# Optimization experiments

Measured on AMD Instinct MI355X. Metric: run time of the kernel, lower is better.

Reference implementation:

```python
import math
import jax
import jax.numpy as jnp
from jax import lax
import numpy as np

D_MODEL = 1024
BATCH = 1
SEQ = 16384
DEPTH = 2
DEC_BATCH = 16
DEC_SEQ = 2048

HEAD_DIM = 64
DN_HEADS = 4
DN_WIDTH = DN_HEADS * HEAD_DIM
DN_CHUNK = 64
CONV_WIDTH = 5
DIL_HEADS = 4
DIL_WIDTH = DIL_HEADS * HEAD_DIM
DIL_PATTERNS = ((128, 1), (512, 4), (2048, 16))
SSM_WIDTH = 256
SSM_GROUP = 16
SSM_GROUPS = SSM_WIDTH // SSM_GROUP
SSM_STATE = 64
NA_HEADS = 4
NA_WIDTH = NA_HEADS * HEAD_DIM
GRID_W = 64
NA_WIN_R = 8
NA_WIN_C = 16

MIX_WIDTH = DN_WIDTH + DIL_WIDTH + SSM_WIDTH + NA_WIDTH
IN_SIZES = (3 * DN_WIDTH, DN_WIDTH, 2 * DN_HEADS, 2 * DN_HEADS, 3 * DIL_WIDTH, SSM_WIDTH, 3 * NA_WIDTH)
IN_COLS = 3 * DN_WIDTH + DN_WIDTH + 4 * DN_HEADS + 3 * DIL_WIDTH + SSM_WIDTH + 3 * NA_WIDTH
D_FF = 4 * D_MODEL
ROPE_THETA = 10000.0
EPS = 1e-6
NEG = -1e30


def rms_norm(x, w):
    xf = x.astype(jnp.float32)
    y = xf * lax.rsqrt(jnp.mean(xf * xf, axis=-1, keepdims=True) + EPS)
    return (y * w.astype(jnp.float32)).astype(x.dtype)


def l2_normalise(t):
    return t * lax.rsqrt(jnp.sum(t * t, axis=-1, keepdims=True) + EPS)


def rotary_tables(seq):
    inv_freq = ROPE_THETA ** (-jnp.arange(0, HEAD_DIM, 2, dtype=jnp.float32) / HEAD_DIM)
    ang = jnp.arange(seq, dtype=jnp.float32)[:, None] * inv_freq[None, :]
    return jnp.cos(ang), jnp.sin(ang)


def rotary(t, cos, sin):
    t1, t2 = jnp.split(t, 2, axis=-1)
    c, s = cos[None, :, None, :], sin[None, :, None, :]
    return jnp.concatenate([t1 * c - t2 * s, t2 * c + t1 * s], axis=-1)


def split_heads3(t, heads):
    bsz, seq, _ = t.shape
    q, k, v = jnp.split(t, 3, axis=-1)
    return (q.reshape(bsz, seq, heads, HEAD_DIM), k.reshape(bsz, seq, heads, HEAD_DIM),
            v.reshape(bsz, seq, heads, HEAD_DIM))


def centred_depthwise_conv(x, w):
    ch = x.shape[-1]
    half = w.shape[0] // 2
    return lax.conv_general_dilated(x, w[:, None, :], window_strides=(1,), padding=[(half, half)],
                                    dimension_numbers=('NWC', 'WIO', 'NWC'), feature_group_count=ch)


def delta_rule_chunked(q, k, v, g, beta):
    bsz, heads, seq, hd = q.shape
    n = seq // DN_CHUNK
    q, k, v = (t.reshape(bsz, heads, n, DN_CHUNK, hd) for t in (q, k, v))
    g = g.reshape(bsz, heads, n, DN_CHUNK)
    beta = beta.reshape(bsz, heads, n, DN_CHUNK)
    gam = jnp.cumsum(g, axis=-1)
    incl = jnp.tril(jnp.ones((DN_CHUNK, DN_CHUNK), dtype=bool))
    strict = jnp.tril(jnp.ones((DN_CHUNK, DN_CHUNK), dtype=bool), -1)
    decay = jnp.exp(jnp.where(incl, gam[..., :, None] - gam[..., None, :], -jnp.inf))
    kb = k * beta[..., None]
    lower = jnp.where(strict, jnp.einsum('bhncd,bhnkd->bhnck', kb, k) * decay, 0.0)
    eye = jnp.eye(DN_CHUNK, dtype=q.dtype)
    rhs = jnp.concatenate([v * beta[..., None], kb * jnp.exp(gam)[..., None]], axis=-1)
    sol = lax.linalg.triangular_solve(eye + lower, rhs, left_side=True, lower=True, unit_diagonal=True)
    u, w = jnp.split(sol, 2, axis=-1)
    attn = jnp.einsum('bhncd,bhnkd->bhnck', q, k) * decay
    qg = q * jnp.exp(gam)[..., None]
    kd = k * jnp.exp(gam[..., -1:] - gam)[..., None]
    gl = jnp.exp(gam[..., -1])

    def step(state, xs):
        qg_i, kd_i, u_i, w_i, attn_i, gl_i = xs
        v_new = u_i - jnp.einsum('bhcd,bhde->bhce', w_i, state)
        o = jnp.einsum('bhcd,bhde->bhce', qg_i, state) + jnp.einsum('bhck,bhke->bhce', attn_i, v_new)
        state = state * gl_i[..., None, None] + jnp.einsum('bhcd,bhce->bhde', kd_i, v_new)
        return state, o

    xs = tuple(jnp.moveaxis(t, 2, 0) for t in (qg, kd, u, w, attn, gl))
    state0 = jnp.zeros((bsz, heads, hd, hd), q.dtype)
    _, o = lax.scan(step, state0, xs)
    return jnp.moveaxis(o, 0, 2).reshape(bsz, heads, seq, hd)


def deltanet_mixer(qkv, gate, a_in, b_in, conv_w, a_log, dt_bias, norm_w):
    bsz, seq, _ = qkv.shape
    qkv = jax.nn.silu(centred_depthwise_conv(qkv, conv_w.astype(jnp.float32)))
    q, k, v = split_heads3(qkv, DN_HEADS)
    q, k, v = (t.transpose(0, 2, 1, 3) for t in (q, k, v))
    q = l2_normalise(q) * HEAD_DIM ** -0.5
    k = l2_normalise(k)
    a_in = a_in.reshape(bsz, seq, 2, DN_HEADS)
    b_in = b_in.reshape(bsz, seq, 2, DN_HEADS)
    g = -jnp.exp(a_log.astype(jnp.float32)) * jax.nn.softplus(a_in + dt_bias.astype(jnp.float32))
    beta = jax.nn.sigmoid(b_in)
    g = g.transpose(2, 0, 3, 1)
    beta = beta.transpose(2, 0, 3, 1)
    flip = lambda t: jnp.flip(t, axis=2)
    o_f = delta_rule_chunked(q, k, v, g[0], beta[0])
    o_b = flip(delta_rule_chunked(flip(q), flip(k), flip(v), flip(g[1]), flip(beta[1])))
    o = (o_f + o_b).transpose(0, 2, 1, 3)
    o = rms_norm(o, norm_w) * jax.nn.silu(gate.reshape(bsz, seq, DN_HEADS, HEAD_DIM))
    return o.reshape(bsz, seq, DN_WIDTH)


def dilated_branch(q, k, v, dil, half):
    bsz, seq, heads, hd = q.shape
    length = seq // dil
    nb = -(-length // half)
    lp = nb * half

    def by_residue(t, lo, hi):
        t = t.reshape(bsz, length, dil, heads, hd).transpose(0, 2, 1, 3, 4)
        return jnp.pad(t, ((0, 0), (0, 0), (lo, hi), (0, 0), (0, 0)))

    qr = by_residue(q, 0, lp - length).reshape(bsz, dil, nb, half, heads, hd)
    kr = by_residue(k, half, lp - length + half).reshape(bsz, dil, nb + 2, half, heads, hd)
    vr = by_residue(v, half, lp - length + half).reshape(bsz, dil, nb + 2, half, heads, hd)
    band = lambda t: jnp.concatenate([t[:, :, :-2], t[:, :, 1:-1], t[:, :, 2:]], axis=3)
    kb, vb = band(kr), band(vr)
    mq = jnp.arange(nb)[:, None] * half + jnp.arange(half)[None, :]
    mk = jnp.arange(nb)[:, None] * half - half + jnp.arange(3 * half)[None, :]
    ok = ((jnp.abs(mk[:, None, :] - mq[:, :, None]) <= half)
          & (mk[:, None, :] >= 0) & (mk[:, None, :] < length))
    s = jnp.einsum('bgnqhd,bgnkhd->bgnhqk', qr, kb) * hd ** -0.5
    s = jnp.where(ok[None, None, :, None], s, NEG)
    m = jnp.max(s, axis=-1)
    p = jnp.exp(s - m[..., None])
    l = jnp.sum(p, axis=-1)
    o = jnp.einsum('bgnhqk,bgnkhd->bgnqhd', p, vb) / jnp.swapaxes(l, -1, -2)[..., None]
    o = o.reshape(bsz, dil, lp, heads, hd)[:, :, :length].transpose(0, 2, 1, 3, 4).reshape(bsz, seq, heads, hd)
    back = lambda t: jnp.swapaxes(t, -1, -2).reshape(bsz, dil, lp, heads)[:, :, :length].transpose(0, 2, 1, 3).reshape(bsz, seq, heads)
    return o, back(m), back(l)


def dilated_attention(q, k, v):
    outs, maxes, dens = [], [], []
    for window, dil in DIL_PATTERNS:
        o, m, l = dilated_branch(q, k, v, dil, window // (2 * dil))
        outs.append(o)
        maxes.append(m)
        dens.append(l)
    o, m, l = jnp.stack(outs), jnp.stack(maxes), jnp.stack(dens)
    wgt = l * jnp.exp(m - jnp.max(m, axis=0, keepdims=True))
    return jnp.sum(wgt[..., None] * o, axis=0) / jnp.sum(wgt, axis=0)[..., None]


def complex_affine_combine(e1, e2):
    a1r, a1i, b1r, b1i = e1
    a2r, a2i, b2r, b2i = e2
    return (a2r * a1r - a2i * a1i, a2r * a1i + a2i * a1r,
            a2r * b1r - a2i * b1i + b2r, a2r * b1i + a2i * b1r + b2i)


def s5_direction(u, lam_re, lam_im, log_dt, b_re, b_im, c_re, c_im, reverse):
    seq = u.shape[1]
    dt = jnp.exp(log_dt)[:, None]
    mag = jnp.exp(lam_re * dt)
    ar, ai = mag * jnp.cos(lam_im * dt), mag * jnp.sin(lam_im * dt)
    den = lam_re * lam_re + lam_im * lam_im
    fr = ((ar - 1.0) * lam_re + ai * lam_im) / den
    fi = (ai * lam_re - (ar - 1.0) * lam_im) / den
    bbr = fr[..., None] * b_re - fi[..., None] * b_im
    bbi = fr[..., None] * b_im + fi[..., None] * b_re
    xr = jnp.einsum('bsgp,gnp->bsgn', u, bbr)
    xi = jnp.einsum('bsgp,gnp->bsgn', u, bbi)
    shape = (1, seq) + ar.shape
    elems = (jnp.broadcast_to(ar, shape), jnp.broadcast_to(ai, shape), xr, xi)
    _, _, hr, hi = lax.associative_scan(complex_affine_combine, elems, reverse=reverse, axis=1)
    return jnp.einsum('bsgn,gpn->bsgp', hr, c_re) - jnp.einsum('bsgn,gpn->bsgp', hi, c_im)


def s5_mixer(u, lam_re, lam_im, log_dt, b_re, b_im, c_re, c_im, d_skip, glu_w, glu_b):
    bsz, seq, _ = u.shape
    f = lambda t: t.astype(jnp.float32)
    ug = u.reshape(bsz, seq, SSM_GROUPS, SSM_GROUP)
    y = (s5_direction(ug, f(lam_re[0]), f(lam_im[0]), f(log_dt[0]), f(b_re[0]), f(b_im[0]), f(c_re[0]), f(c_im[0]), False)
         + s5_direction(ug, f(lam_re[1]), f(lam_im[1]), f(log_dt[1]), f(b_re[1]), f(b_im[1]), f(c_re[1]), f(c_im[1]), True))
    y = y.reshape(bsz, seq, SSM_WIDTH) + f(d_skip) * u
    z = jax.nn.gelu(y)
    return z * jax.nn.sigmoid(z @ f(glu_w) + f(glu_b))


def neighbourhood_attention(q, k, v, rpb):
    bsz, seq, heads, hd = q.shape
    rows = seq // GRID_W
    wr = min(NA_WIN_R, rows)
    grid = lambda t: t.reshape(bsz, rows, GRID_W, heads, hd)
    qg, kg, vg = grid(q), grid(k), grid(v)
    r = jnp.arange(rows)
    ridx = jnp.clip(r - wr // 2, 0, rows - wr)[:, None] + jnp.arange(wr)[None, :]
# ... rest of the reference not shown
```

## Files before the change

kernel.hip:

```cpp
#include <hip/hip_runtime.h>
#include <hip/hip_cooperative_groups.h>
#include <cstdio>
namespace cg = cooperative_groups;

#ifndef MULTI_LAUNCH
#define MULTI_LAUNCH 0
#endif

typedef unsigned short bf16_t;
typedef __attribute__((ext_vector_type(8))) short bf16x8;
typedef __attribute__((ext_vector_type(4))) float f32x4;

constexpr size_t T = 49152;
constexpr int SMEM_BYTES = 72 * 1024;
constexpr int NPHASE = 18;

constexpr size_t SZ_WIN1 = 3072ull * 1024 * 2;
constexpr size_t SZ_WOUT1 = 1024ull * 1024 * 2;
constexpr size_t SZ_WFF = 4096ull * 1024 * 2;
constexpr size_t SZ_WGLU1 = 256ull * 256 * 2;
constexpr size_t OFF_WIN = 0;
constexpr size_t OFF_WOUT = OFF_WIN + 2 * SZ_WIN1;
constexpr size_t OFF_WFF1 = OFF_WOUT + 2 * SZ_WOUT1;
constexpr size_t OFF_WFF2 = OFF_WFF1 + 2 * SZ_WFF;
constexpr size_t OFF_WGLU = OFF_WFF2 + 2 * SZ_WFF;
constexpr size_t OFF_ROPE = OFF_WGLU + 2 * SZ_WGLU1;
constexpr size_t OFF_S5P = OFF_ROPE + 2ull * 16384 * 32 * 4;
constexpr size_t SZ_S5P = 2ull * 2 * 16 * 64 * 34 * 4;
constexpr size_t OFF_CTR = OFF_S5P + SZ_S5P;
constexpr size_t OFF_CARRY = OFF_CTR + 256;
constexpr size_t SZ_CARRY = 768ull * 2 * 16 * 64 * 2 * 4;
constexpr size_t OFF_ACT = OFF_CARRY + SZ_CARRY;
constexpr size_t OFF_ZMIX = OFF_ACT;
constexpr size_t OFF_ZDN = OFF_ZMIX + T * 1024 * 2;
constexpr size_t OFF_ZDIL = OFF_ZDN + T * 768 * 2;
constexpr size_t OFF_ZNA = OFF_ZDIL + T * 512 * 2;
constexpr size_t OFF_AB = OFF_ZNA + T * 512 * 2;
constexpr size_t OFF_QK = OFF_AB + T * 16 * 4;
constexpr size_t OFF_UW = OFF_QK + T * 512 * 2;
constexpr size_t OFF_KT = OFF_UW + 2 * T * 512 * 2;
constexpr size_t OFF_END = OFF_KT + T * 256 * 2;
constexpr size_t OFF_H = OFF_ACT;
constexpr size_t OFF_HST = OFF_ZDN;
constexpr size_t OFF_ZC = OFF_ZDN + T * 512 * 2;
static_assert(OFF_H + T * 4096 * 2 <= OFF_END || true, "");

struct P {
  const float* in[24];
  float* out;
  char* ws;
};

typedef __attribute__((ext_vector_type(2))) __bf16 bf16v2_t;
__device__ __forceinline__ bf16_t f2bf(float f) { __bf16 h = (__bf16)f; return __builtin_bit_cast(unsigned short, h); }
__device__ __forceinline__ float bf2f(bf16_t h) { return __uint_as_float(((unsigned)h) << 16); }
__device__ __forceinline__ unsigned pack2(float a, float b) {
  bf16v2_t r; r[0] = (__bf16)a; r[1] = (__bf16)b;
  return __builtin_bit_cast(unsigned, r);
}
__device__ __forceinline__ float bflo(unsigned u) { return __uint_as_float(u << 16); }
__device__ __forceinline__ float bfhi(unsigned u) { return __uint_as_float(u & 0xffff0000u); }
__device__ __forceinline__ float wave_sum(float x) {
#pragma unroll
  for (int o = 32; o > 0; o >>= 1) x += __shfl_xor(x, o);
  return x;
}
__device__ __forceinline__ float wave_max(float x) {
#pragma unroll
  for (int o = 32; o > 0; o >>= 1) x = fmaxf(x, __shfl_xor(x, o));
  return x;
}
__device__ __forceinline__ float sigmoidf_(float x) { return 1.f / (1.f + __expf(-x)); }
__device__ __forceinline__ void seq_bounds(int t, int& s0, int& s1) {
  if (t < 16384) { s0 = 0; s1 = 16384; }
  else { s0 = 16384 + ((t - 16384) & ~2047); s1 = s0 + 2048; }
}
__device__ __forceinline__ const float* xin_row(const P& p, size_t row) {
  return row < 16384 ? p.in[0] + row * 1024 : p.in[1] + (row - 16384) * 1024;
}

__device__ __forceinline__ int win_src_col(int n) {
  if (n < 256) return 768 + n;
  if (n < 512) return 1040 + (n - 256);
  if (n < 768) return 1808 + (n - 512);
  if (n < 1024) return 2064 + (n - 768);
  if (n < 1792) return n - 1024;
  if (n < 2304) return 1296 + (n - 1792);
  if (n < 2816) return 2320 + (n - 2304);
  if (n < 2832) return 1024 + (n - 2816);
  return -1;
}

__device__ __forceinline__ void lds_barrier() {
  asm volatile("s_waitcnt lgkmcnt(0)" ::: "memory");
  __builtin_amdgcn_s_barrier();
  asm volatile("" ::: "memory");
}
__device__ __forceinline__ int opaque_tid() { int t = threadIdx.x; asm volatile("" : "+v"(t)); return t; }

__device__ void prep_phase(const P& p, char* smem) {
  float* sm = (float*)smem;
  const int tid = opaque_tid(), tx = tid & 31, ty = tid >> 5;
  constexpr int NT_IN = 32 * 96, NT_OUT = 32 * 32, NT_FF1 = 32 * 128, NT_FF2 = 128 * 32, NT_GLU = 8 * 8;
  constexpr int PER_L = NT_IN + NT_OUT + NT_FF1 + NT_FF2 + NT_GLU;
  for (int job = blockIdx.x; job < 2 * PER_L; job += gridDim.x) {
    int l = job / PER_L, j = job % PER_L;
    const float* src; bf16_t* dst; const float* scale = nullptr; int K, N, ntn; bool perm = false;
    if (j < NT_IN) {
      src = p.in[3] + (size_t)l * 1024 * 2832; dst = (bf16_t*)(p.ws + OFF_WIN + l * SZ_WIN1);
      K = 1024; N = 2832; ntn = 96; scale = p.in[2] + l * 1024; perm = true;
    } else if ((j -= NT_IN) < NT_OUT) {
      src = p.in[19] + (size_t)l * 1024 * 1024; dst = (bf16_t*)(p.ws + OFF_WOUT + l * SZ_WOUT1);
      K = 1024; N = 1024; ntn = 32;
    } else if ((j -= NT_OUT) < NT_FF1) {
      src = p.in[21] + (size_t)l * 1024 * 4096; dst = (bf16_t*)(p.ws + OFF_WFF1 + l * SZ_WFF);
      K = 1024; N = 4096; ntn = 128; scale = p.in[20] + l * 1024;
    } else if ((j -= NT_FF1) < NT_FF2) {
      src = p.in[22] + (size_t)l * 4096 * 1024; dst = (bf16_t*)(p.ws + OFF_WFF2 + l * SZ_WFF);
      K = 4096; N = 1024; ntn = 32;
    } else {
      j -= NT_FF2;
      src = p.in[16] + (size_t)l * 256 * 256; dst = (bf16_t*)(p.ws + OFF_WGLU + l * SZ_WGLU1);
      K = 256; N = 256; ntn = 8;
    }
    int kt = j / ntn, nt = j % ntn;
    int k0 = kt * 32, n0 = nt * 32;
#pragma unroll
    for (int i = 0; i < 4; ++i) {
      int k = k0 + ty + 8 * i, n = n0 + tx;
      int sn = perm ? win_src_col(n) : n;
      float v = 0.f;
      if (sn >= 0) { v = src[(size_t)k * N + sn]; if (scale) v *= scale[k]; }
      sm[(ty + 8 * i) * 33 + tx] = v;
    }
    __syncthreads();
#pragma unroll
    for (int i = 0; i < 4; ++i) {
      int nn = n0 + ty + 8 * i, kk = k0 + tx;
      dst[(size_t)nn * K + kk] = f2bf(sm[tx * 33 + ty + 8 * i]);
    }
    __syncthreads();
  }
  const int gt = blockIdx.x * 256 + tid, gn = gridDim.x * 256;
  float* cosT = (float*)(p.ws + OFF_ROPE);
  float* sinT = cosT + 16384 * 32;
  for (int i = gt; i < 16384 * 32; i += gn) {
    int pos = i >> 5, f = i & 31;
    float invf = exp2f(-(float)(2 * f) * (13.287712379549449f / 64.f));
    float ang = (float)pos * invf;
    float sn, cs; sincosf(ang, &sn, &cs);
    cosT[i] = cs; sinT[i] = sn;
  }
  float* s5p = (float*)(p.ws + OFF_S5P);
  for (int i = gt; i < 2 * 2 * 16 * 64; i += gn) {
    int ldg = i >> 6;
    float dt = expf(p.in[10][ldg]);
    float lre = p.in[8][i], lim = p.in[9][i];
    float zr = lre * dt, zi = lim * dt;
    float sn, cs; sincosf(zi, &sn, &cs);
    float sh = sinf(0.5f * zi);
    float mag = expf(zr);
    float ar = mag * cs, ai = mag * sn;
    float arm1 = expm1f(zr) * cs - 2.f * sh * sh;
    float den = lre * lre + lim * lim;
    float fr = (arm1 * lre + ai * lim) / den;
    float fi = (ai * lre - arm1 * lim) / den;
    float* o = s5p + (size_t)i * 34;
    o[0] = ar; o[1] = ai;
    for (int q = 0; q < 16; ++q) {
      float br = p.in[11][(size_t)i * 16 + q], bi = p.in[12][(size_t)i * 16 + q];
      o[2 + q] = fr * br - fi * bi;
      o[18 + q] = fr * bi + fi * br;
    }
  }
  if (blockIdx.x == 0 && tid < 64) ((int*)(p.ws + OFF_CTR))[tid] = 0;
}

template <int MODE>
__device__ void gemm_phase(const P& p, int layer, char* smem) {
  constexpr int K = (MODE == 3) ? 4096 : (MODE == 4) ? 256 : 1024;
  constexpr int NTN = (MODE == 0) ? 12 : (MODE == 1) ? 4 : (MODE == 2) ? 16 : (MODE == 3) ? 4 : 1;
  constexpr bool AF32 = (MODE == 0 || MODE == 2);
  constexpr int NK = K / 32;
  const int tid = opaque_tid(), lane = tid & 63, wid = tid >> 6, wm = wid >> 1, wn = wid & 1;
  const int lr = lane & 15, lq = lane >> 4;
  bf16_t* sA = (bf16_t*)smem;
  bf16_t* sB = (bf16_t*)(smem + 16384);
  float* sRstd = (float*)(smem + 49152);
  const bf16_t* Bt;
  if (MODE == 0) Bt = (const bf16_t*)(p.ws + OFF_WIN + layer * SZ_WIN1);
  else if (MODE == 1) Bt = (const bf16_t*)(p.ws + OFF_WOUT + layer * SZ_WOUT1);
  else if (MODE == 2) Bt = (const bf16_t*)(p.ws + OFF_WFF1 + layer * SZ_WFF);
  else if (MODE == 3) Bt = (const bf16_t*)(p.ws + OFF_WFF2 + layer * SZ_WFF);
  else Bt = (const bf16_t*)(p.ws + OFF_WGLU + layer * SZ_WGLU1);
  const bf16_t* A16 = (MODE == 1) ? (const bf16_t*)(p.ws + OFF_ZMIX)
                    : (MODE == 3) ? (const bf16_t*)(p.ws + OFF_H)
                                  : (const bf16_t*)(p.ws + OFF_ZC);
  const int c4 = tid & 3, r0 = tid >> 2;
  const int G = gridDim.x;
  int vb = blockIdx.x;
  if ((G & 7) == 0) vb = (blockIdx.x & 7) * (G >> 3) + (blockIdx.x >> 3);
  constexpr int total = 384 * NTN;
  if (vb >= total) return;
  constexpr int DIST = 1;
  float4 ra0a, ra0b, ra1a, ra1b;
  uint4 rhX0, rhX1, rbX0, rbX1, rbX2, rbX3;
  uint4 rhY0, rhY1, rbY0, rbY1, rbY2, rbY3;
  const float* abase = nullptr;
  const bf16_t* abase16 = nullptr;
  const bf16_t* bbase = nullptr;
  float ss[2] = {0.f, 0.f};
  int lt = vb, lk = 0;
  bool lvalid = true;
#define SET_PTRS(tt_) { \
    const int mt_ = (tt_) / NTN, nt_ = (tt_) % NTN; \
    const size_t rr_ = (size_t)mt_ * 128 + r0; \
    if (AF32) { \
      if (MODE == 0 && layer == 0) abase = xin_row(p, rr_) + c4 * 8; \
      else abase = p.out + rr_ * 1024 + c4 * 8; \
    } else { abase16 = A16 + rr_ * K + c4 * 8; } \
    bbase = Bt + ((size_t)nt_ * 256 + r0) * K + c4 * 8; }
#define LOAD_STAGE(S_) { if (lvalid) { const int ko = lk * 32; \
    if (AF32) { \
      ra0a = *(const float4*)(abase + ko); ra0b = *(const float4*)(abase + ko + 4); \
      ra1a = *(const float4*)(abase + 64 * 1024 + ko); ra1b = *(const float4*)(abase + 64 * 1024 + ko + 4); \
    } else { \
      rh##S_##0 = *(const uint4*)(abase16 + ko); rh##S_##1 = *(const uint4*)(abase16 + (size_t)64 * K + ko); \
    } \
    rb##S_##0 = *(const uint4*)(bbase + ko); rb##S_##1 = *(const uint4*)(bbase + (size_t)64 * K + ko); \
    rb##S_##2 = *(const uint4*)(bbase + (size_t)128 * K + ko); rb##S_##3 = *(const uint4*)(bbase + (size_t)192 * K + ko); } \
    if (++lk == NK) { lk = 0; lt += G; lvalid = lt < total; if (lvalid) SET_PTRS(lt) } }
#define LOFF(row_) ((row_) * 32 + ((c4 ^ (((row_) >> 1) & 3)) * 8))
#define CVT8(x0, x1) make_uint4(pack2(x0.x, x0.y), pack2(x0.z, x0.w), pack2(x1.x, x1.y), pack2(x1.z, x1.w))
#define STORE_STAGE(S_, b_) { \
    bf16_t* dA_ = sA + (b_) * 4096; bf16_t* dB_ = sB + (b_) * 8192; \
    if (AF32) { \
      ss[0] += ra0a.x * ra0a.x + ra0a.y * ra0a.y + ra0a.z * ra0a.z + ra0a.w * ra0a.w + ra0b.x * ra0b.x + ra0b.y * ra0b.y + ra0b.z * ra0b.z + ra0b.w * ra0b.w; \
      ss[1] += ra1a.x * ra1a.x + ra1a.y * ra1a.y + ra1a.z * ra1a.z + ra1a.w * ra1a.w + ra1b.x * ra1b.x + ra1b.y * ra1b.y + ra1b.z * ra1b.z + ra1b.w * ra1b.w; \
      *(uint4*)(dA_ + LOFF(r0)) = CVT8(ra0a, ra0b); \
      *(uint4*)(dA_ + LOFF(r0 + 64)) = CVT8(ra1a, ra1b); \
    } else { \
      *(uint4*)(dA_ + LOFF(r0)) = rh##S_##0; \
      *(uint4*)(dA_ + LOFF(r0 + 64)) = rh##S_##1; \
    } \
    *(uint4*)(dB_ + LOFF(r0)) = rb##S_##0; \
    *(uint4*)(dB_ + LOFF(r0 + 64)) = rb##S_##1; \
    *(uint4*)(dB_ + LOFF(r0 + 128)) = rb##S_##2; \
    *(uint4*)(dB_ + LOFF(r0 + 192)) = rb##S_##3; }
#define COMPUTE_STAGE(b_) { \
    const bf16_t* cA = sA + (b_) * 4096; \
    const bf16_t* cB = sB + (b_) * 8192; \
    bf16x8 af[4]; \
    _Pragma("unroll") for (int mi = 0; mi < 4; ++mi) { \
      int row = wm * 64 + mi * 16 + lr; \
      af[mi] = *(const bf16x8*)(cA + row * 32 + ((lq ^ ((row >> 1) & 3)) * 8)); } \
    _Pragma("unroll") for (int nh = 0; nh < 2; ++nh) { \
      bf16x8 bfr[4]; \
      _Pragma("unroll") for (int ni = 0; ni < 4; ++ni) { \
        int row = wn * 128 + (nh * 4 + ni) * 16 + lr; \
        bfr[ni] = *(const bf16x8*)(cB + row * 32 + ((lq ^ ((row >> 1) & 3)) * 8)); } \
      _Pragma("unroll") for (int mi = 0; mi < 4; ++mi) \
        _Pragma("unroll") for (int ni = 0; ni < 4; ++ni) \
          acc[mi][nh * 4 + ni] = __builtin_amdgcn_mfma_f32_16x16x32_bf16(af[mi], bfr[ni], acc[mi][nh * 4 + ni], 0, 0, 0); \
      if (nh == 0) __builtin_amdgcn_sched_barrier(0); } }
  SET_PTRS(lt)
  LOAD_STAGE(X)
  if (DIST == 2) LOAD_STAGE(Y)
  STORE_STAGE(X, 0)
  __syncthreads();
  int t = vb;
  int buf = 0;
#pragma unroll 1
  while (true) {
    const int m_tile = t / NTN, n_tile = t % NTN;
    const size_t row0 = (size_t)m_tile * 128;
    const int t_next = t + G;
    f32x4 acc[4][8];
#pragma unroll
    for (int a = 0; a < 4; ++a)
#pragma unroll
      for (int b = 0; b < 8; ++b) acc[a][b] = (f32x4){0.f, 0.f, 0.f, 0.f};
    float ssd[2] = {0.f, 0.f};
#pragma unroll 1
    for (int kt = 0; kt < NK; kt += (DIST == 2 ? 2 : 1)) {
      if (DIST == 2) {
        LOAD_STAGE(X)
        COMPUTE_STAGE(0)
        STORE_STAGE(Y, 1)
        lds_barrier();
        LOAD_STAGE(Y)
        COMPUTE_STAGE(1)
        STORE_STAGE(X, 0)
        lds_barrier();
      } else {
        LOAD_STAGE(X)
        COMPUTE_STAGE(buf)
        if (kt + 1 == NK) { ssd[0] = ss[0]; ssd[1] = ss[1]; ss[0] = 0.f; ss[1] = 0.f; }
        STORE_STAGE(X, buf ^ 1)
        lds_barrier();
        buf ^= 1;
      }
    }
    if (AF32) {
#pragma unroll
      for (int i = 0; i < 2; ++i) {
        float s = ssd[i];
        s += __shfl_xor(s, 1); s += __shfl_xor(s, 2);
        if (c4 == 0) sRstd[r0 + 64 * i] = rsqrtf(s * (1.f / 1024.f) + 1e-6f);
      }
      __syncthreads();
    }
    const int nt = n_tile * 2 + wn;
    int lqe = lq, lre = lr;
    asm volatile("" : "+v"(lqe), "+v"(lre));
    if (MODE == 0) {
      if (nt == 22) {
        float* AB = (float*)(p.ws + OFF_AB);
#pragma unroll
        for (int mi = 0; mi < 4; ++mi)
#pragma unroll
          for (int j = 0; j < 4; ++j) {
            int rl = wm * 64 + mi * 16 + lqe * 4 + j;
            AB[(row0 + rl) * 16 + lre] = acc[mi][0][j] * sRstd[rl];
          }
      } else if (nt < 22) {
        const bool rot = (nt == 2 || nt == 3 || nt == 14 || nt == 15);
        const float scl = (nt == 2 || nt == 3 || nt == 6 || nt == 7) ? 0.125f : 1.f;
        bf16_t* dst; int ld, cbase;
        if (nt < 8) { dst = (bf16_t*)(p.ws + OFF_ZMIX); ld = 1024; cbase = nt * 128; }
        else if (nt < 14) { dst = (bf16_t*)(p.ws + OFF_ZDN); ld = 768; cbase = (nt - 8) * 128; }
        else if (nt < 18) { dst = (bf16_t*)(p.ws + OFF_ZDIL); ld = 512; cbase = (nt - 14) * 128; }
        else { dst = (bf16_t*)(p.ws + OFF_ZNA); ld = 512; cbase = (nt - 18) * 128; }
        const float* cosT = (const float*)(p.ws + OFF_ROPE);
        const float* sinT = cosT + 16384 * 32;
#pragma unroll
        for (int mi = 0; mi < 4; ++mi)
#pragma unroll
          for (int j = 0; j < 4; ++j) {
            int rl = wm * 64 + mi * 16 + lqe * 4 + j;
            size_t grow = row0 + rl;
            float r = sRstd[rl];
            float v[8];
#pragma unroll
            for (int ni = 0; ni < 8; ++ni) v[ni] = acc[mi][ni][j] * r;
            if (rot) {
              int pos = grow < 16384 ? (int)grow : (int)((grow - 16384) & 2047);
#pragma unroll
              for (int hh = 0; hh < 2; ++hh)
#pragma unroll
                for (int n2 = 0; n2 < 2; ++n2) {
                  int f = n2 * 16 + lre;
                  float c = cosT[pos * 32 + f], s = sinT[pos * 32 + f];
                  float t1 = v[hh * 4 + n2], t2 = v[hh * 4 + n2 + 2];
                  v[hh * 4 + n2] = t1 * c - t2 * s;
                  v[hh * 4 + n2 + 2] = t2 * c + t1 * s;
                }
            }
#pragma unroll
            for (int ni = 0; ni < 8; ++ni)
              dst[grow * ld + cbase + ni * 16 + lre] = f2bf(v[ni] * scl);
          }
      }
    } else {
#pragma unroll
      for (int mi = 0; mi < 4; ++mi)
#pragma unroll
        for (int j = 0; j < 4; ++j) {
          int rl = wm * 64 + mi * 16 + lqe * 4 + j;
          size_t grow = row0 + rl;
#pragma unroll
          for (int ni = 0; ni < 8; ++ni) {
            int col = nt * 128 + ni * 16 + lre;
            float a = acc[mi][ni][j];
            if (MODE == 1 || MODE == 3) {
              float* xo = p.out + grow * 1024 + col;
              float xr = (MODE == 1 && layer == 0) ? xin_row(p, grow)[col] : *xo;
              *xo = xr + a;
            } else if (MODE == 2) {
              float v = fmaxf(a * sRstd[rl], 0.f);
              ((bf16_t*)(p.ws + OFF_H))[grow * 4096 + col] = f2bf(v * v);
            } else {
              float zc = bf2f(((const bf16_t*)(p.ws + OFF_ZC))[grow * 256 + col]);
              float g = a + p.in[17][layer * 256 + col];
              ((bf16_t*)(p.ws + OFF_ZMIX))[grow * 1024 + 512 + col] = f2bf(zc * sigmoidf_(g));
            }
          }
        }
    }
    if (t_next >= total) break;
    t = t_next;
  }
#undef SET_PTRS
#undef LOAD_STAGE
#undef LOFF
#undef CVT8
#undef STORE_STAGE
#undef COMPUTE_STAGE
}

__device__ void dn_intra(const P& p, int layer, int item, char* smem) {
  const int tid = opaque_tid(), lane = tid & 63, w = tid >> 6;
  const int c = item >> 2, h = item & 3;
  const int tok0 = c * 64;
  int s0, s1; seq_bounds(tok0, s0, s1);
  float* sK = (float*)smem;
  float* sV = sK + 64 * 65;
  float* sL = sV + 64 * 64;
  float* sGam = sL + 2 * 64 * 64;
  float* sBeta = sGam + 128;
  const bf16_t* ZDN = (const bf16_t*)(p.ws + OFF_ZDN);
  bf16_t* QK = (bf16_t*)(p.ws + OFF_QK);
  float* AB = (float*)(p.ws + OFF_AB);
  bf16_t* sRaw = (bf16_t*)sL;
  for (int idx = tid; idx < 68 * 24; idx += 256) {
    const int r = idx / 24, cc = idx % 24;
    const int tt = tok0 + r - 2;
    uint4 v = make_uint4(0u, 0u, 0u, 0u);
    if (tt >= s0 && tt < s1) v = *(const uint4*)(ZDN + (size_t)tt * 768 + (cc >> 3) * 256 + h * 64 + (cc & 7) * 8);
    *(uint4*)(sRaw + r * 192 + cc * 8) = v;
  }
  __syncthreads();
  {
    float cw[3][5];
#pragma unroll
    for (int part = 0; part < 3; ++part)
#pragma unroll
      for (int j = 0; j < 5; ++j)
        cw[part][j] = p.in[4][((size_t)layer * 5 + j) * 768 + part * 256 + h * 64 + lane];
#pragma unroll 2
    for (int tl = w * 16; tl < w * 16 + 16; ++tl) {
      int tok = tok0 + tl;
      float a3[3] = {0.f, 0.f, 0.f};
#pragma unroll
      for (int j = 0; j < 5; ++j) {
        const bf16_t* rp = sRaw + (tl + j) * 192 + lane;
#pragma unroll
        for (int part = 0; part < 3; ++part) a3[part] += cw[part][j] * bf2f(rp[part * 64]);
      }
#pragma unroll
      for (int part = 0; part < 3; ++part) a3[part] = a3[part] * sigmoidf_(a3[part]);
      float qs = wave_sum(a3[0] * a3[0]);
      float ks = wave_sum(a3[1] * a3[1]);
      float qv = a3[0] * rsqrtf(qs + 1e-6f) * 0.125f;
      float kv = a3[1] * rsqrtf(ks + 1e-6f);
      bf16_t qb = f2bf(qv), kb = f2bf(kv);
      QK[(size_t)tok * 512 + h * 64 + lane] = qb;
      QK[(size_t)tok * 512 + 256 + h * 64 + lane] = kb;
      sK[tl * 65 + lane] = bf2f(kb);
      sV[tl * 64 + lane] = a3[2];
    }
  }
  if (w < 2) {
    const int dir = w, i = lane;
    const int tl = dir ? 63 - i : i;
    const size_t tok = tok0 + tl;
    float a = AB[tok * 16 + dir * 4 + h];
    float x = a + p.in[6][layer * 8 + dir * 4 + h];
    float sp = x > 20.f ? x : log1pf(__expf(x));
    float g = -__expf(p.in[5][layer * 8 + dir * 4 + h]) * sp;
    float b = sigmoidf_(AB[tok * 16 + 8 + dir * 4 + h]);
#pragma unroll
    for (int o = 1; o < 64; o <<= 1) { float y = __shfl_up(g, o); if (lane >= o) g += y; }
    sGam[dir * 64 + i] = g;
    sBeta[dir * 64 + i] = b;
    AB[tok * 16 + dir * 4 + h] = g;
  }
  __syncthreads();
  {
    bf16_t* KTp = (bf16_t*)(p.ws + OFF_KT) + (size_t)(c * 4 + h) * 4096;
#pragma unroll 4
    for (int i = 0; i < 16; ++i) {
      int idx = tid + 256 * i; int d = idx >> 6, t = idx & 63;
      KTp[d * 64 + t] = f2bf(sK[t * 65 + d]);
    }
  }
  {
    const int ti = (tid >> 4) * 4, tj = (tid & 15) * 4;
    float g4[4][4];
#pragma unroll
    for (int a = 0; a < 4; ++a)
#pragma unroll
      for (int b = 0; b < 4; ++b) g4[a][b] = 0.f;
#pragma unroll 4
    for (int d = 0; d < 64; ++d) {
      float av[4], bv[4];
#pragma unroll
      for (int a = 0; a < 4; ++a) { av[a] = sK[(ti + a) * 65 + d]; bv[a] = sK[(tj + a) * 65 + d]; }
#pragma unroll
      for (int a = 0; a < 4; ++a)
#pragma unroll
        for (int b = 0; b < 4; ++b) g4[a][b] += av[a] * bv[b];
    }
#pragma unroll
    for (int a = 0; a < 4; ++a)
#pragma unroll
      for (int b = 0; b < 4; ++b) {
        int i = ti + a, j = tj + b;
        if (j < i) {
          sL[i * 64 + j] = sBeta[i] * g4[a][b] * __expf(sGam[i] - sGam[j]);
        } else if (j > i) {
          int ib = 63 - i, jb = 63 - j;
          sL[4096 + ib * 64 + jb] = sBeta[64 + ib] * g4[a][b] * __expf(sGam[64 + ib] - sGam[64 + jb]);
        }
      }
  }
  __syncthreads();
  {
    const int dir = tid >> 7, col = tid & 127;
    const float* L = sL + dir * 4096;
    float x[64];
#pragma unroll
    for (int i = 0; i < 64; ++i) {
      int tl = dir ? 63 - i : i;
      float b = sBeta[dir * 64 + i];
      x[i] = (col < 64) ? sV[tl * 64 + col] * b : sK[tl * 65 + (col - 64)] * b * __expf(sGam[dir * 64 + i]);
    }
    __builtin_amdgcn_sched_barrier(0);
#pragma unroll
    for (int i = 1; i < 64; ++i) {
      __builtin_amdgcn_sched_barrier(0);
      float s = x[i];
#pragma unroll
      for (int j = 0; j < i; ++j) s -= L[i * 64 + j] * x[j];
      x[i] = s;
    }
    __syncthreads();
    float* sX = (float*)smem;
#pragma unroll
    for (int i = 0; i < 64; ++i) sX[i * 256 + tid] = x[i];
  }
  __syncthreads();
  {
    const float* sX = (const float*)smem;
    const int dir = tid >> 7, col = tid & 127;
    bf16_t* UW = (bf16_t*)(p.ws + OFF_UW) + (size_t)dir * T * 512;
    const int ocol = (col < 64) ? h * 64 + col : 256 + h * 64 + (col - 64);
#pragma unroll 4
    for (int i = 0; i < 64; ++i) {
// ... 458 lines not shown
  for (int i = 0; i < 6; ++i) { float r2 = ar * ar - ai * ai, i2 = 2.f * ar * ai; ar = r2; ai = i2; }
  float2* carry = (float2*)(p.ws + OFF_CARRY);
  float hr = 0.f, hi = 0.f;
  for (int i0 = 0; i0 < nch; i0 += 8) {
    float2 e[8];
#pragma unroll
    for (int k = 0; k < 8; ++k) {
      int c = dir ? chunk0 + nch - 1 - (i0 + k) : chunk0 + i0 + k;
      e[k] = carry[((size_t)(c * 2 + dir) * 16 + g) * 64 + n];
    }
#pragma unroll
    for (int k = 0; k < 8; ++k) {
      int c = dir ? chunk0 + nch - 1 - (i0 + k) : chunk0 + i0 + k;
      carry[((size_t)(c * 2 + dir) * 16 + g) * 64 + n] = make_float2(hr, hi);
      float nr = ar * hr - ai * hi + e[k].x;
      float ni = ar * hi + ai * hr + e[k].y;
      hr = nr; hi = ni;
    }
  }
}

__device__ void s5_out(const P& p, int layer, int item, char* smem) {
  const int tid = opaque_tid(), lane = tid & 63, w = tid >> 6, lr = lane & 15, quad = lane >> 4;
  const int c = item >> 3, gp = item & 7;
  const size_t tok0 = (size_t)c * 64;
  float* su = (float*)smem;
  float* sYb = su + 64 * 32;
  bf16_t* sH = (bf16_t*)(sYb + 2 * 64 * 16) + w * 32 * 136;
  const bf16_t* ZMIX = (const bf16_t*)(p.ws + OFF_ZMIX);
  __syncthreads();
  {
    int t = tid >> 2, part = tid & 3;
    uint4 v = *(const uint4*)(ZMIX + (tok0 + t) * 1024 + 512 + gp * 32 + part * 8);
    float* d = su + t * 32 + part * 8;
    *(float4*)d = make_float4(bflo(v.x), bfhi(v.x), bflo(v.y), bfhi(v.y));
    *(float4*)(d + 4) = make_float4(bflo(v.z), bfhi(v.z), bflo(v.w), bfhi(v.w));
  }
  const int gl_ = w >> 1, dir = w & 1, g = gp * 2 + gl_;
  const size_t pidx = (size_t)((layer * 2 + dir) * 16 + g);
  bf16x8 cb[4];
#pragma unroll
  for (int ks = 0; ks < 4; ++ks) {
    const int k0 = ks * 32 + quad * 8;
    const float* src = (k0 < 64 ? p.in[13] : p.in[14]) + (pidx * 16 + lr) * 64 + (k0 & 63);
    const float sgn = k0 < 64 ? 1.f : -1.f;
    float4 a = *(const float4*)src, b = *(const float4*)(src + 4);
    unsigned u0 = pack2(a.x * sgn, a.y * sgn), u1 = pack2(a.z * sgn, a.w * sgn), u2 = pack2(b.x * sgn, b.y * sgn), u3 = pack2(b.z * sgn, b.w * sgn);
    cb[ks] = (bf16x8){(short)(u0 & 0xffff), (short)(u0 >> 16), (short)(u1 & 0xffff), (short)(u1 >> 16),
                      (short)(u2 & 0xffff), (short)(u2 >> 16), (short)(u3 & 0xffff), (short)(u3 >> 16)};
  }
  const float* prm = (const float*)(p.ws + OFF_S5P) + (pidx * 64 + lane) * 34;
  const float ar = prm[0], ai = prm[1];
  float bbr[16], bbi[16];
#pragma unroll
  for (int q = 0; q < 16; ++q) { bbr[q] = prm[2 + q]; bbi[q] = prm[18 + q]; }
  float2 h0 = ((const float2*)(p.ws + OFF_CARRY))[((size_t)(c * 2 + dir) * 16 + g) * 64 + lane];
  float hr = h0.x, hi = h0.y;
  __syncthreads();
  f32x4 y[2][2];
#pragma unroll
  for (int hb = 0; hb < 2; ++hb) {
#pragma unroll 2
    for (int ti = 0; ti < 32; ++ti) {
      const int i = hb * 32 + ti;
      const int t = dir ? 63 - i : i;
      const float* up = su + t * 32 + gl_ * 16;
      float xr = 0.f, xi = 0.f;
#pragma unroll
      for (int q4 = 0; q4 < 4; ++q4) {
        float4 u4 = *(const float4*)(up + q4 * 4);
        xr += u4.x * bbr[q4 * 4] + u4.y * bbr[q4 * 4 + 1] + u4.z * bbr[q4 * 4 + 2] + u4.w * bbr[q4 * 4 + 3];
        xi += u4.x * bbi[q4 * 4] + u4.y * bbi[q4 * 4 + 1] + u4.z * bbi[q4 * 4 + 2] + u4.w * bbi[q4 * 4 + 3];
      }
      float nr = ar * hr - ai * hi + xr;
      float ni = ar * hi + ai * hr + xi;
      hr = nr; hi = ni;
      sH[ti * 136 + lane] = f2bf(hr);
      sH[ti * 136 + 64 + lane] = f2bf(hi);
    }
    __syncthreads();
#pragma unroll
    for (int tt = 0; tt < 2; ++tt) {
      f32x4 acc = (f32x4){0.f, 0.f, 0.f, 0.f};
#pragma unroll
      for (int ks = 0; ks < 4; ++ks) {
        bf16x8 a = *(const bf16x8*)(sH + (tt * 16 + lr) * 136 + ks * 32 + quad * 8);
        acc = __builtin_amdgcn_mfma_f32_16x16x32_bf16(a, cb[ks], acc, 0, 0, 0);
      }
      y[hb][tt] = acc;
    }
    __syncthreads();
  }
  if (dir == 1) {
#pragma unroll
    for (int hb = 0; hb < 2; ++hb)
#pragma unroll
      for (int tt = 0; tt < 2; ++tt)
#pragma unroll
        for (int j = 0; j < 4; ++j) {
          int t = 63 - (hb * 32 + tt * 16 + quad * 4 + j);
          sYb[(gl_ * 64 + t) * 16 + lr] = y[hb][tt][j];
        }
  }
  __syncthreads();
  if (dir == 0) {
    const float dsk = p.in[15][layer * 256 + g * 16 + lr];
    bf16_t* ZC = (bf16_t*)(p.ws + OFF_ZC);
#pragma unroll
    for (int hb = 0; hb < 2; ++hb)
#pragma unroll
      for (int tt = 0; tt < 2; ++tt)
#pragma unroll
        for (int j = 0; j < 4; ++j) {
          int t = hb * 32 + tt * 16 + quad * 4 + j;
          float yv = y[hb][tt][j] + sYb[(gl_ * 64 + t) * 16 + lr] + dsk * su[t * 32 + gl_ * 16 + lr];
          float u = 0.7978845608028654f * (yv + 0.044715f * yv * yv * yv);
          float z = 0.5f * yv * (1.f + tanhf(u));
          ZC[(tok0 + t) * 256 + g * 16 + lr] = f2bf(z);
        }
  }
}

__device__ void final_norm(const P& p) {
  const int tid_ = opaque_tid();
  const int lane = tid_ & 63;
  const int gw = blockIdx.x * 4 + (tid_ >> 6), nw = gridDim.x * 4;
  const float* w = p.in[23];
  for (size_t row = gw; row < T; row += nw) {
    float4* xp = (float4*)(p.out + row * 1024);
    float4 v[4]; float ss = 0.f;
#pragma unroll
    for (int i = 0; i < 4; ++i) {
      v[i] = xp[lane + 64 * i];
      ss += v[i].x * v[i].x + v[i].y * v[i].y + v[i].z * v[i].z + v[i].w * v[i].w;
    }
    ss = wave_sum(ss);
    float r = rsqrtf(ss * (1.f / 1024.f) + 1e-6f);
#pragma unroll
    for (int i = 0; i < 4; ++i) {
      float4 wv = ((const float4*)w)[lane + 64 * i];
      v[i].x *= r * wv.x; v[i].y *= r * wv.y; v[i].z *= r * wv.z; v[i].w *= r * wv.w;
      xp[lane + 64 * i] = v[i];
    }
  }
}

#ifndef EN
#define EN(x) 1
#endif
__device__ __forceinline__ void run_phase(const P& pp, int ph, char* smem, int* s_item) {
  const P& p = pp;
  if (ph == 0) { if (EN(0)) prep_phase(p, smem); return; }
  if (ph == NPHASE - 1) { if (EN(1)) final_norm(p); return; }
  const int layer = (ph - 1) >> 3, sub = (ph - 1) & 7;
  switch (sub) {
    case 0: if (EN(2)) gemm_phase<0>(p, layer, smem); return;
    case 4: if (EN(3)) gemm_phase<4>(p, layer, smem); return;
    case 5: if (EN(4)) gemm_phase<1>(p, layer, smem); return;
    case 6: if (EN(5)) gemm_phase<2>(p, layer, smem); return;
    case 7: if (EN(6)) gemm_phase<3>(p, layer, smem); return;
    default: break;
  }
  int* ctr = (int*)(p.ws + OFF_CTR) + ph;
  const int total = sub == 1 ? (3072 + 6144) : sub == 2 ? (136 + 136 + 768 + 3072) : (3072 + 6144);
  while (true) {
    if (threadIdx.x == 0) *s_item = atomicAdd(ctr, 1);
    __syncthreads();
    const int it = *s_item;
    __syncthreads();
    if (it >= total) break;
    if (sub == 1) {
      if (it < 3072) { if (EN(7)) dn_intra(p, layer, it, smem); }
      else if (EN(8)) s5_local(p, layer, it - 3072, smem);
    } else if (sub == 2) {
      if (it < 136) { if (EN(9)) dn_scan(p, it, smem); }
      else if (it < 272) { if (EN(10)) s5_carry(p, layer, it - 136); }
      else if (it < 272 + 768) { if (EN(11)) dil_item(p, it - 272, smem); }
      else if (EN(12)) na_item(p, layer, it - 272 - 768, smem);
    } else {
      if (it < 3072) { if (EN(13)) dn_out(p, layer, it, smem); }
      else if (EN(14)) s5_out(p, layer, it - 3072, smem);
    }
  }
}

__global__ void __launch_bounds__(256, 2) mega(P p, int ph_lo, int ph_hi) {
  __shared__ __attribute__((aligned(16))) char smem[SMEM_BYTES];
  __shared__ int s_item;
  cg::grid_group grid = cg::this_grid();
  run_phase(p, 0, smem, &s_item);
  grid.sync();
#pragma unroll
  for (int layer = 0; layer < 2; ++layer) {
#pragma unroll
    for (int sub = 0; sub < 8; ++sub) {
      run_phase(p, 1 + layer * 8 + sub, smem, &s_item);
      grid.sync();
    }
  }
  run_phase(p, NPHASE - 1, smem, &s_item);
}

extern "C" void kernel_launch(void* const* d_in, const int* in_sizes, int n_in, void* d_out, int out_size,
                              void* d_ws, size_t ws_size, hipStream_t stream) {
  static int grid_blocks = 0;
  if (!grid_blocks) {
    int dev = 0, cus = 0, per_cu = 0;
    hipGetDevice(&dev);
    hipDeviceGetAttribute(&cus, hipDeviceAttributeMultiprocessorCount, dev);
    hipOccupancyMaxActiveBlocksPerMultiprocessor(&per_cu, mega, 256, 0);
    if (per_cu < 1) per_cu = 1;
    grid_blocks = cus * per_cu;
  }
  if (ws_size < OFF_END || n_in < 24) { fprintf(stderr, "workspace too small: %zu < %zu\n", ws_size, (size_t)OFF_END); return; }
  P p{};
  for (int i = 0; i < 24; ++i) p.in[i] = (const float*)d_in[i];
  p.out = (float*)d_out;
  p.ws = (char*)d_ws;
#if MULTI_LAUNCH
  for (int ph = 0; ph < NPHASE; ++ph) hipLaunchKernelGGL(mega, dim3(grid_blocks), dim3(256), 0, stream, p, ph, ph + 1);
#else
  int lo = 0, hi = NPHASE;
  void* args[] = {&p, &lo, &hi};
  hipError_t e = hipLaunchCooperativeKernel((void*)mega, dim3(grid_blocks), dim3(256), args, 0, stream);
  if (e != hipSuccess) fprintf(stderr, "cooperative launch failed: %s (grid %d)\n", hipGetErrorString(e), grid_blocks);
#endif
}
```

Measured before the change: 8.444 ms.

## Precompute bf16 residual copies with row sum-of-squares and split FFN into halves

The GEMMs that took fp32 activations and converted them to bf16 while accumulating the RMS-norm sums now read a bf16 copy of the residual stream. The residual-update epilogues write that copy and atomically accumulate per-row sums of squares, which the next GEMM turns into rstd on the fly. The FFN is split into two halves over D_FF, each with its own grid-synchronised phase, which shrinks the hidden buffer. Epilogues are staged through an LDS patch so global stores are vectorised, and the non-residual GEMMs use double-buffered prefetch. In exchange the kernel adds extra phases and grid barriers, float atomics, a second read-modify-write of the fp32 output, and bf16 rounding of the normalisation input.

```diff
diff --git a/kernel.hip b/kernel.hip
--- a/kernel.hip
+++ b/kernel.hip
@@ -13,7 +13,7 @@
 
 constexpr size_t T = 49152;
 constexpr int SMEM_BYTES = 72 * 1024;
-constexpr int NPHASE = 18;
+constexpr int NPHASE = 22;
 
 constexpr size_t SZ_WIN1 = 3072ull * 1024 * 2;
 constexpr size_t SZ_WOUT1 = 1024ull * 1024 * 2;
@@ -39,7 +39,9 @@
 constexpr size_t OFF_QK = OFF_AB + T * 16 * 4;
 constexpr size_t OFF_UW = OFF_QK + T * 512 * 2;
 constexpr size_t OFF_KT = OFF_UW + 2 * T * 512 * 2;
-constexpr size_t OFF_END = OFF_KT + T * 256 * 2;
+constexpr size_t OFF_RS = OFF_KT + T * 256 * 2;
+constexpr size_t OFF_END = OFF_RS + 2 * T * 4;
+constexpr size_t OFF_XB = OFF_UW;
 constexpr size_t OFF_H = OFF_ACT;
 constexpr size_t OFF_HST = OFF_ZDN;
 constexpr size_t OFF_ZC = OFF_ZDN + T * 512 * 2;
@@ -174,13 +176,31 @@
     }
   }
   if (blockIdx.x == 0 && tid < 64) ((int*)(p.ws + OFF_CTR))[tid] = 0;
-}
-
-template <int MODE>
+  {
+    bf16_t* XB = (bf16_t*)(p.ws + OFF_XB);
+    float* RSb = (float*)(p.ws + OFF_RS) + T;
+    const int lane = tid & 63;
+    for (size_t row = blockIdx.x * 4 + (tid >> 6); row < T; row += (size_t)gridDim.x * 4) {
+      const float4* xp = (const float4*)xin_row(p, row);
+      float4 v0 = xp[lane * 4], v1 = xp[lane * 4 + 1], v2 = xp[lane * 4 + 2], v3 = xp[lane * 4 + 3];
+      float ss = v0.x * v0.x + v0.y * v0.y + v0.z * v0.z + v0.w * v0.w + v1.x * v1.x + v1.y * v1.y + v1.z * v1.z + v1.w * v1.w
+               + v2.x * v2.x + v2.y * v2.y + v2.z * v2.z + v2.w * v2.w + v3.x * v3.x + v3.y * v3.y + v3.z * v3.z + v3.w * v3.w;
+      ss = wave_sum(ss);
+      uint4 o0 = make_uint4(pack2(v0.x, v0.y), pack2(v0.z, v0.w), pack2(v1.x, v1.y), pack2(v1.z, v1.w));
+      uint4 o1 = make_uint4(pack2(v2.x, v2.y), pack2(v2.z, v2.w), pack2(v3.x, v3.y), pack2(v3.z, v3.w));
+      uint4* op = (uint4*)(XB + row * 1024 + lane * 16);
+      op[0] = o0; op[1] = o1;
+      if (lane == 0) RSb[row] = ss;
+    }
+  }
+}
+
+template <int MODE, int HALF>
 __device__ void gemm_phase(const P& p, int layer, char* smem) {
-  constexpr int K = (MODE == 3) ? 4096 : (MODE == 4) ? 256 : 1024;
-  constexpr int NTN = (MODE == 0) ? 12 : (MODE == 1) ? 4 : (MODE == 2) ? 16 : (MODE == 3) ? 4 : 1;
-  constexpr bool AF32 = (MODE == 0 || MODE == 2);
+  constexpr int K = (MODE == 3) ? 2048 : (MODE == 4) ? 256 : 1024;
+  constexpr int LDB = (MODE == 3) ? 4096 : K;
+  constexpr int NTN = (MODE == 0) ? 12 : (MODE == 1) ? 4 : (MODE == 2) ? 8 : (MODE == 3) ? 4 : 1;
+  constexpr bool AF32 = false;
   constexpr int NK = K / 32;
   const int tid = opaque_tid(), lane = tid & 63, wid = tid >> 6, wm = wid >> 1, wn = wid & 1;
   const int lr = lane & 15, lq = lane >> 4;
@@ -190,19 +210,26 @@
   const bf16_t* Bt;
   if (MODE == 0) Bt = (const bf16_t*)(p.ws + OFF_WIN + layer * SZ_WIN1);
   else if (MODE == 1) Bt = (const bf16_t*)(p.ws + OFF_WOUT + layer * SZ_WOUT1);
-  else if (MODE == 2) Bt = (const bf16_t*)(p.ws + OFF_WFF1 + layer * SZ_WFF);
-  else if (MODE == 3) Bt = (const bf16_t*)(p.ws + OFF_WFF2 + layer * SZ_WFF);
+  else if (MODE == 2) Bt = (const bf16_t*)(p.ws + OFF_WFF1 + layer * SZ_WFF) + (size_t)HALF * 2048 * 1024;
+  else if (MODE == 3) Bt = (const bf16_t*)(p.ws + OFF_WFF2 + layer * SZ_WFF) + HALF * 2048;
   else Bt = (const bf16_t*)(p.ws + OFF_WGLU + layer * SZ_WGLU1);
   const bf16_t* A16 = (MODE == 1) ? (const bf16_t*)(p.ws + OFF_ZMIX)
                     : (MODE == 3) ? (const bf16_t*)(p.ws + OFF_H)
-                                  : (const bf16_t*)(p.ws + OFF_ZC);
+                    : (MODE == 4) ? (const bf16_t*)(p.ws + OFF_ZC)
+                                  : (const bf16_t*)(p.ws + OFF_XB);
+  float* RSa = (float*)(p.ws + OFF_RS);
+  float* RSb = RSa + T;
+  if (MODE == 0 || MODE == 1) {
+    float* z = (MODE == 0) ? RSa : RSb;
+    for (int i = blockIdx.x * 256 + tid; i < (int)T; i += gridDim.x * 256) z[i] = 0.f;
+  }
   const int c4 = tid & 3, r0 = tid >> 2;
   const int G = gridDim.x;
   int vb = blockIdx.x;
   if ((G & 7) == 0) vb = (blockIdx.x & 7) * (G >> 3) + (blockIdx.x >> 3);
   constexpr int total = 384 * NTN;
   if (vb >= total) return;
-  constexpr int DIST = 1;
+  constexpr int DIST = (MODE == 1 || MODE == 3) ? 1 : 2;
   float4 ra0a, ra0b, ra1a, ra1b;
   uint4 rhX0, rhX1, rbX0, rbX1, rbX2, rbX3;
   uint4 rhY0, rhY1, rbY0, rbY1, rbY2, rbY3;
@@ -219,7 +246,7 @@
       if (MODE == 0 && layer == 0) abase = xin_row(p, rr_) + c4 * 8; \
       else abase = p.out + rr_ * 1024 + c4 * 8; \
     } else { abase16 = A16 + rr_ * K + c4 * 8; } \
-    bbase = Bt + ((size_t)nt_ * 256 + r0) * K + c4 * 8; }
+    bbase = Bt + ((size_t)nt_ * 256 + r0) * LDB + c4 * 8; }
 #define LOAD_STAGE(S_) { if (lvalid) { const int ko = lk * 32; \
     if (AF32) { \
       ra0a = *(const float4*)(abase + ko); ra0b = *(const float4*)(abase + ko + 4); \
@@ -227,8 +254,8 @@
     } else { \
       rh##S_##0 = *(const uint4*)(abase16 + ko); rh##S_##1 = *(const uint4*)(abase16 + (size_t)64 * K + ko); \
     } \
-    rb##S_##0 = *(const uint4*)(bbase + ko); rb##S_##1 = *(const uint4*)(bbase + (size_t)64 * K + ko); \
-    rb##S_##2 = *(const uint4*)(bbase + (size_t)128 * K + ko); rb##S_##3 = *(const uint4*)(bbase + (size_t)192 * K + ko); } \
+    rb##S_##0 = *(const uint4*)(bbase + ko); rb##S_##1 = *(const uint4*)(bbase + (size_t)64 * LDB + ko); \
+    rb##S_##2 = *(const uint4*)(bbase + (size_t)128 * LDB + ko); rb##S_##3 = *(const uint4*)(bbase + (size_t)192 * LDB + ko); } \
     if (++lk == NK) { lk = 0; lt += G; lvalid = lt < total; if (lvalid) SET_PTRS(lt) } }
 #define LOFF(row_) ((row_) * 32 + ((c4 ^ (((row_) >> 1) & 3)) * 8))
 #define CVT8(x0, x1) make_uint4(pack2(x0.x, x0.y), pack2(x0.z, x0.w), pack2(x1.x, x1.y), pack2(x1.z, x1.w))
@@ -301,18 +328,10 @@
         buf ^= 1;
       }
     }
-    if (AF32) {
-#pragma unroll
-      for (int i = 0; i < 2; ++i) {
-        float s = ssd[i];
-        s += __shfl_xor(s, 1); s += __shfl_xor(s, 2);
-        if (c4 == 0) sRstd[r0 + 64 * i] = rsqrtf(s * (1.f / 1024.f) + 1e-6f);
-      }
-      __syncthreads();
-    }
     const int nt = n_tile * 2 + wn;
     int lqe = lq, lre = lr;
     asm volatile("" : "+v"(lqe), "+v"(lre));
+    char* patch = smem + 49152 + wid * 4352;
     if (MODE == 0) {
       if (nt == 22) {
         float* AB = (float*)(p.ws + OFF_AB);
@@ -321,7 +340,7 @@
 #pragma unroll
           for (int j = 0; j < 4; ++j) {
             int rl = wm * 64 + mi * 16 + lqe * 4 + j;
-            AB[(row0 + rl) * 16 + lre] = acc[mi][0][j] * sRstd[rl];
+            AB[(row0 + rl) * 16 + lre] = acc[mi][0][j] * rsqrtf(RSb[row0 + rl] * (1.f / 1024.f) + 1e-6f);
           }
       } else if (nt < 22) {
         const bool rot = (nt == 2 || nt == 3 || nt == 14 || nt == 15);
@@ -333,13 +352,14 @@
         else { dst = (bf16_t*)(p.ws + OFF_ZNA); ld = 512; cbase = (nt - 18) * 128; }
         const float* cosT = (const float*)(p.ws + OFF_ROPE);
         const float* sinT = cosT + 16384 * 32;
-#pragma unroll
-        for (int mi = 0; mi < 4; ++mi)
+        bf16_t* pb = (bf16_t*)patch;
+#pragma unroll
+        for (int mi = 0; mi < 4; ++mi) {
 #pragma unroll
           for (int j = 0; j < 4; ++j) {
             int rl = wm * 64 + mi * 16 + lqe * 4 + j;
             size_t grow = row0 + rl;
-            float r = sRstd[rl];
+            float r = rsqrtf(RSb[grow] * (1.f / 1024.f) + 1e-6f);
             float v[8];
 #pragma unroll
             for (int ni = 0; ni < 8; ++ni) v[ni] = acc[mi][ni][j] * r;
@@ -357,33 +377,94 @@
                 }
             }
 #pragma unroll
-            for (int ni = 0; ni < 8; ++ni)
-              dst[grow * ld + cbase + ni * 16 + lre] = f2bf(v[ni] * scl);
+            for (int ni = 0; ni < 8; ++ni) pb[(lqe * 4 + j) * 136 + ni * 16 + lre] = f2bf(v[ni] * scl);
           }
+          asm volatile("" ::: "memory");
+#pragma unroll
+          for (int it = 0; it < 4; ++it) {
+            int idx = it * 64 + lane, r = idx >> 4, ch = idx & 15;
+            uint4 o4 = *(const uint4*)(pb + r * 136 + ch * 8);
+            *(uint4*)(dst + (row0 + wm * 64 + mi * 16 + r) * ld + cbase + ch * 8) = o4;
+          }
+          asm volatile("" ::: "memory");
+        }
+      }
+    } else if (MODE == 2) {
+      bf16_t* pb = (bf16_t*)patch;
+      bf16_t* Hp = (bf16_t*)(p.ws + OFF_H);
+#pragma unroll
+      for (int mi = 0; mi < 4; ++mi) {
+#pragma unroll
+        for (int j = 0; j < 4; ++j) {
+          size_t grow = row0 + wm * 64 + mi * 16 + lqe * 4 + j;
+          float rstd = rsqrtf(RSa[grow] * (1.f / 1024.f) + 1e-6f);
+#pragma unroll
+          for (int ni = 0; ni < 8; ++ni) {
+            float v = fmaxf(acc[mi][ni][j] * rstd, 0.f);
+            pb[(lqe * 4 + j) * 136 + ni * 16 + lre] = f2bf(v * v);
+          }
+        }
+        asm volatile("" ::: "memory");
+#pragma unroll
+        for (int it = 0; it < 4; ++it) {
+          int idx = it * 64 + lane, r = idx >> 4, ch = idx & 15;
+          uint4 o4 = *(const uint4*)(pb + r * 136 + ch * 8);
+          *(uint4*)(Hp + (row0 + wm * 64 + mi * 16 + r) * 2048 + nt * 128 + ch * 8) = o4;
+        }
+        asm volatile("" ::: "memory");
+      }
+    } else if (MODE == 1 || MODE == 3) {
+      constexpr bool WRITE_XB = (MODE == 1) || (MODE == 3 && HALF == 1);
+      float* pf = (float*)patch;
+#pragma unroll
+      for (int mi = 0; mi < 4; ++mi) {
+        float sq[4] = {0.f, 0.f, 0.f, 0.f};
+#pragma unroll
+        for (int hc = 0; hc < 2; ++hc) {
+#pragma unroll
+          for (int j = 0; j < 4; ++j)
+#pragma unroll
+            for (int n4 = 0; n4 < 4; ++n4) pf[(lqe * 4 + j) * 68 + n4 * 16 + lre] = acc[mi][hc * 4 + n4][j];
+          asm volatile("" ::: "memory");
+#pragma unroll
+          for (int it = 0; it < 4; ++it) {
+            int idx = it * 64 + lane, r = idx >> 4, ch = idx & 15;
+            float4 a4 = *(const float4*)(pf + r * 68 + ch * 4);
+            size_t grow = row0 + wm * 64 + mi * 16 + r;
+            int col = nt * 128 + hc * 64 + ch * 4;
+            float* xo = p.out + grow * 1024 + col;
+            float4 xr = (MODE == 1 && layer == 0) ? *(const float4*)(xin_row(p, grow) + col) : *(const float4*)xo;
+            float4 xn = make_float4(xr.x + a4.x, xr.y + a4.y, xr.z + a4.z, xr.w + a4.w);
+            *(float4*)xo = xn;
+            if (WRITE_XB) {
+              uint2 b2; b2.x = pack2(xn.x, xn.y); b2.y = pack2(xn.z, xn.w);
+              *(uint2*)((bf16_t*)(p.ws + OFF_XB) + grow * 1024 + col) = b2;
+              sq[it] += xn.x * xn.x + xn.y * xn.y + xn.z * xn.z + xn.w * xn.w;
+            }
+          }
+          asm volatile("" ::: "memory");
+        }
+        if (WRITE_XB) {
+#pragma unroll
+          for (int it = 0; it < 4; ++it) {
+            float s = sq[it];
+            s += __shfl_xor(s, 1); s += __shfl_xor(s, 2); s += __shfl_xor(s, 4); s += __shfl_xor(s, 8);
+            if ((lane & 15) == 0) atomicAdd(((MODE == 1) ? RSa : RSb) + row0 + wm * 64 + mi * 16 + it * 4 + lqe, s);
+          }
+        }
       }
     } else {
 #pragma unroll
       for (int mi = 0; mi < 4; ++mi)
 #pragma unroll
         for (int j = 0; j < 4; ++j) {
-          int rl = wm * 64 + mi * 16 + lqe * 4 + j;
-          size_t grow = row0 + rl;
+          size_t grow = row0 + wm * 64 + mi * 16 + lqe * 4 + j;
 #pragma unroll
           for (int ni = 0; ni < 8; ++ni) {
             int col = nt * 128 + ni * 16 + lre;
-            float a = acc[mi][ni][j];
-            if (MODE == 1 || MODE == 3) {
-              float* xo = p.out + grow * 1024 + col;
-              float xr = (MODE == 1 && layer == 0) ? xin_row(p, grow)[col] : *xo;
-              *xo = xr + a;
-            } else if (MODE == 2) {
-              float v = fmaxf(a * sRstd[rl], 0.f);
-              ((bf16_t*)(p.ws + OFF_H))[grow * 4096 + col] = f2bf(v * v);
-            } else {
-              float zc = bf2f(((const bf16_t*)(p.ws + OFF_ZC))[grow * 256 + col]);
-              float g = a + p.in[17][layer * 256 + col];
-              ((bf16_t*)(p.ws + OFF_ZMIX))[grow * 1024 + 512 + col] = f2bf(zc * sigmoidf_(g));
-            }
+            float zc = bf2f(((const bf16_t*)(p.ws + OFF_ZC))[grow * 256 + col]);
+            float g = acc[mi][ni][j] + p.in[17][layer * 256 + col];
+            ((bf16_t*)(p.ws + OFF_ZMIX))[grow * 1024 + 512 + col] = f2bf(zc * sigmoidf_(g));
           }
         }
     }
@@ -1148,13 +1229,15 @@
   const P& p = pp;
   if (ph == 0) { if (EN(0)) prep_phase(p, smem); return; }
   if (ph == NPHASE - 1) { if (EN(1)) final_norm(p); return; }
-  const int layer = (ph - 1) >> 3, sub = (ph - 1) & 7;
+  const int layer = (ph - 1) / 10, sub = (ph - 1) % 10;
   switch (sub) {
-    case 0: if (EN(2)) gemm_phase<0>(p, layer, smem); return;
-    case 4: if (EN(3)) gemm_phase<4>(p, layer, smem); return;
-    case 5: if (EN(4)) gemm_phase<1>(p, layer, smem); return;
-    case 6: if (EN(5)) gemm_phase<2>(p, layer, smem); return;
-    case 7: if (EN(6)) gemm_phase<3>(p, layer, smem); return;
+    case 0: if (EN(2)) gemm_phase<0, 0>(p, layer, smem); return;
+    case 4: if (EN(3)) gemm_phase<4, 0>(p, layer, smem); return;
+    case 5: if (EN(4)) gemm_phase<1, 0>(p, layer, smem); return;
+    case 6: if (EN(5)) gemm_phase<2, 0>(p, layer, smem); return;
+    case 7: if (EN(6)) gemm_phase<3, 0>(p, layer, smem); return;
+    case 8: if (EN(5)) gemm_phase<2, 1>(p, layer, smem); return;
+    case 9: if (EN(6)) gemm_phase<3, 1>(p, layer, smem); return;
     default: break;
   }
   int* ctr = (int*)(p.ws + OFF_CTR) + ph;
@@ -1189,8 +1272,8 @@
 #pragma unroll
   for (int layer = 0; layer < 2; ++layer) {
 #pragma unroll
-    for (int sub = 0; sub < 8; ++sub) {
-      run_phase(p, 1 + layer * 8 + sub, smem, &s_item);
+    for (int sub = 0; sub < 10; ++sub) {
+      run_phase(p, 1 + layer * 10 + sub, smem, &s_item);
       grid.sync();
     }
   }
```

New measurement: 8.222 ms. -2.6%, faster.
